# Optimization experiments

Hardware: AMD Instinct MI355X
Metric: run time of the kernel (lower is better)

Reference implementation:

```python
"""Hybrid decoder block: parallel head groups (HGRN2 gated linear recurrence + Mamba-2 SSD)
sharing one combined input projection and one output projection, sandwich RMSNorm around
the mixer and around a dense SwiGLU FFN.

Inputs : x (BATCH, SEQ, D_MODEL) float32 plus per-layer parameters stacked on a leading DEPTH axis.
Output : (BATCH, SEQ, D_MODEL)
"""
import math
import jax, jax.numpy as jnp
from jax import lax

D_MODEL = 2048
BATCH = 2
SEQ = 8192
DEPTH = 1

HG_HEADS = 8
HG_DK = 128
HG_DV = 128
HG_KEY = HG_HEADS * HG_DK
HG_VAL = HG_HEADS * HG_DV
HG_CHUNK = 64
SSD_HEADS = 16
SSD_HEADDIM = 64
SSD_WIDTH = SSD_HEADS * SSD_HEADDIM
SSD_GROUPS = 2
SSD_HPG = SSD_HEADS // SSD_GROUPS
SSD_STATE = 128
SSD_CONV = 4
SSD_CHUNK = 128
SSD_CONV_DIM = SSD_WIDTH + 2 * SSD_GROUPS * SSD_STATE
D_MIX = HG_VAL + SSD_WIDTH
D_FF = ((8 * D_MODEL + 3 * 256 - 1) // (3 * 256)) * 256
NORM_EPS = 1e-6
IN_SPLITS = (HG_KEY, HG_KEY, HG_VAL, HG_VAL, SSD_WIDTH, SSD_CONV_DIM, SSD_HEADS)
N_IN = HG_KEY * 2 + HG_VAL * 2 + SSD_WIDTH + SSD_CONV_DIM + SSD_HEADS


def _split_points():
    pts, acc = [], 0
    for s in IN_SPLITS[:-1]:
        acc += s
        pts.append(acc)
    return pts


def rms_norm(x, w):
    xf = x.astype(jnp.float32)
    y = xf * lax.rsqrt(jnp.mean(xf * xf, axis=-1, keepdims=True) + NORM_EPS)
    return (y * w.astype(jnp.float32)).astype(x.dtype)


def group_rms_norm(x, w, n_groups):
    xf = x.astype(jnp.float32)
    shp = xf.shape
    xg = xf.reshape(shp[:-1] + (n_groups, shp[-1] // n_groups))
    xg = xg * lax.rsqrt(jnp.mean(xg * xg, axis=-1, keepdims=True) + NORM_EPS)
    return xg.reshape(shp) * w.astype(jnp.float32)


def hgrn2_mixer(q_raw, f_raw, i_in, g_in, lb, norm_w):
    """HGRN2: f = lb + (1-lb) sigmoid(.), S_t = diag(f_t) S_{t-1} + (1-f_t) i_t^T, o_t = S_t^T q_t.
    Chunkwise: exact pairwise intra-chunk decays, state carried across chunks by lax.scan."""
    bsz, seqlen, _ = q_raw.shape
    nc = seqlen // HG_CHUNK
    q = jax.nn.silu(q_raw.astype(jnp.float32)) * (HG_DK ** -0.5)
    forget = lb + (1.0 - lb) * jax.nn.sigmoid(f_raw.astype(jnp.float32))
    log_f = jnp.log(forget)
    k = 1.0 - forget
    v = i_in.astype(jnp.float32)

    def to_chunks(t, d):
        return t.reshape(bsz, nc, HG_CHUNK, HG_HEADS, d).transpose(1, 0, 3, 2, 4)

    causal = jnp.tril(jnp.ones((HG_CHUNK, HG_CHUNK), dtype=bool))

    def step(S, inp):
        qc, kc, vc, gc = inp
        b = jnp.cumsum(gc, axis=2)
        rel = jnp.where(causal[:, :, None], b[:, :, :, None, :] - b[:, :, None, :, :], -jnp.inf)
        scores = jnp.sum(qc[:, :, :, None, :] * kc[:, :, None, :, :] * jnp.exp(rel), axis=-1)
        o = (jnp.einsum('bhts,bhsv->bhtv', scores, vc)
             + jnp.einsum('bhtk,bhkv->bhtv', qc * jnp.exp(b), S))
        b_last = b[:, :, -1, :]
        S_new = (S * jnp.exp(b_last)[..., None]
                 + jnp.einsum('bhsk,bhsv->bhkv', kc * jnp.exp(b_last[:, :, None, :] - b), vc))
        return S_new, o

    S0 = jnp.zeros((bsz, HG_HEADS, HG_DK, HG_DV), jnp.float32)
    _, o = lax.scan(step, S0, (to_chunks(q, HG_DK), to_chunks(k, HG_DK),
                               to_chunks(v, HG_DV), to_chunks(log_f, HG_DK)))
    o = o.transpose(1, 0, 3, 2, 4).reshape(bsz, seqlen, HG_VAL)
    o = group_rms_norm(o, norm_w, HG_HEADS) * jax.nn.silu(g_in.astype(jnp.float32))
    return o.astype(q_raw.dtype)


def causal_depthwise_conv(u, w, b):
    ch = u.shape[-1]
    out = lax.conv_general_dilated(u, w[:, None, :].astype(u.dtype), window_strides=(1,),
                                   padding=[(SSD_CONV - 1, 0)],
                                   dimension_numbers=('NWC', 'WIO', 'NWC'),
                                   feature_group_count=ch)
    return out + b.astype(u.dtype)


def ssd_chunked(x, a, Bm, Cm):
    """Mamba-2 SSD with scalar per-head decay, chunked form.
    x (B,L,G,Hg,P) already multiplied by dt; a (B,L,G,Hg) = dt*A; Bm, Cm (B,L,G,N)."""
    bsz, seqlen = x.shape[:2]
    nc = seqlen // SSD_CHUNK
    x = x.reshape(bsz, nc, SSD_CHUNK, SSD_GROUPS, SSD_HPG, SSD_HEADDIM)
    a = a.reshape(bsz, nc, SSD_CHUNK, SSD_GROUPS, SSD_HPG)
    Bm = Bm.reshape(bsz, nc, SSD_CHUNK, SSD_GROUPS, SSD_STATE)
    Cm = Cm.reshape(bsz, nc, SSD_CHUNK, SSD_GROUPS, SSD_STATE)
    a_cs = jnp.cumsum(a, axis=2)
    tril = jnp.tril(jnp.ones((SSD_CHUNK, SSD_CHUNK), dtype=bool))
    seg = jnp.where(tril[:, :, None, None], a_cs[:, :, :, None] - a_cs[:, :, None, :], -jnp.inf)
    decay_in = jnp.exp(seg)
    cb = jnp.einsum('bctgn,bcsgn->bctsg', Cm, Bm)
    y_diag = jnp.einsum('bctsgh,bcsghp->bctghp', cb[..., None] * decay_in, x)
    decay_states = jnp.exp(a_cs[:, :, -1:] - a_cs)
    states = jnp.einsum('bcsgn,bcsghp->bcghpn', Bm, x * decay_states[..., None])
    states = jnp.concatenate([jnp.zeros_like(states[:, :1]), states], axis=1)
    chunk_tot = jnp.pad(a_cs[:, :, -1], ((0, 0), (1, 0), (0, 0), (0, 0)))
    cs2 = jnp.cumsum(chunk_tot, axis=1)
    trilc = jnp.tril(jnp.ones((nc + 1, nc + 1), dtype=bool))
    seg_c = jnp.where(trilc[:, :, None, None], cs2[:, :, None] - cs2[:, None, :], -jnp.inf)
    new_states = jnp.einsum('bzcgh,bcghpn->bzghpn', jnp.exp(seg_c), states)
    prev = new_states[:, :-1]
    y_off = jnp.einsum('bctgn,bcghpn->bctghp', Cm, prev) * jnp.exp(a_cs)[..., None]
    return (y_diag + y_off).reshape(bsz, seqlen, SSD_GROUPS, SSD_HPG, SSD_HEADDIM)


def ssd_mixer(z, xbc, dt_raw, conv_w, conv_b, dt_bias, a_log, d_skip, norm_w):
    bsz, seqlen, _ = z.shape
    xbc = jax.nn.silu(causal_depthwise_conv(xbc, conv_w, conv_b)).astype(jnp.float32)
    xs = xbc[..., :SSD_WIDTH].reshape(bsz, seqlen, SSD_GROUPS, SSD_HPG, SSD_HEADDIM)
    Bm = xbc[..., SSD_WIDTH:SSD_WIDTH + SSD_GROUPS * SSD_STATE].reshape(bsz, seqlen, SSD_GROUPS, SSD_STATE)
    Cm = xbc[..., SSD_WIDTH + SSD_GROUPS * SSD_STATE:].reshape(bsz, seqlen, SSD_GROUPS, SSD_STATE)
    dt = jax.nn.softplus(dt_raw.astype(jnp.float32) + dt_bias.astype(jnp.float32))
    dt = dt.reshape(bsz, seqlen, SSD_GROUPS, SSD_HPG)
    A = -jnp.exp(a_log.astype(jnp.float32)).reshape(SSD_GROUPS, SSD_HPG)
    y = ssd_chunked(xs * dt[..., None], dt * A, Bm, Cm)
    y = y + d_skip.astype(jnp.float32).reshape(SSD_GROUPS, SSD_HPG)[:, :, None] * xs
    y = y.reshape(bsz, seqlen, SSD_WIDTH)
    y = group_rms_norm(y * jax.nn.silu(z.astype(jnp.float32)), norm_w, SSD_GROUPS)
    return y.astype(z.dtype)


def setup_inputs(seed: int = 0) -> dict:
    key = jax.random.key(seed)
    ks = jax.random.split(key, 20)
    f32 = jnp.float32

    def nrm(k, shape, scale):
        return jax.random.normal(k, shape, f32) * scale

    x = nrm(ks[0], (BATCH, SEQ, D_MODEL), 1.0)
    pre_mix_norm_w = 1.0 + nrm(ks[1], (DEPTH, D_MODEL), 0.02)
    w_in = nrm(ks[2], (DEPTH, D_MODEL, N_IN), D_MODEL ** -0.5)
    lb_logits = nrm(ks[3], (DEPTH + 1, HG_KEY), 0.5)
    conv_w = nrm(ks[4], (DEPTH, SSD_CONV, SSD_CONV_DIM), SSD_CONV ** -0.5)
    conv_b = nrm(ks[5], (DEPTH, SSD_CONV_DIM), 0.02)
    dt0 = jnp.exp(jax.random.uniform(ks[6], (DEPTH, SSD_HEADS), f32, math.log(1e-3), math.log(1e-1)))
    dt_bias = dt0 + jnp.log(-jnp.expm1(-dt0))
    a_log = jnp.log(jax.random.uniform(ks[7], (DEPTH, SSD_HEADS), f32, 1.0, 16.0))
    d_skip = 1.0 + nrm(ks[8], (DEPTH, SSD_HEADS), 0.1)
    hgrn_norm_w = 1.0 + nrm(ks[9], (DEPTH, HG_VAL), 0.02)
    ssd_norm_w = 1.0 + nrm(ks[10], (DEPTH, SSD_WIDTH), 0.02)
    w_out = nrm(ks[11], (DEPTH, D_MIX, D_MODEL), D_MIX ** -0.5)
    post_mix_norm_w = 1.0 + nrm(ks[12], (DEPTH, D_MODEL), 0.02)
    pre_ffn_norm_w = 1.0 + nrm(ks[13], (DEPTH, D_MODEL), 0.02)
    w_gate = nrm(ks[14], (DEPTH, D_MODEL, D_FF), D_MODEL ** -0.5)
    w_up = nrm(ks[15], (DEPTH, D_MODEL, D_FF), D_MODEL ** -0.5)
    w_down = nrm(ks[16], (DEPTH, D_FF, D_MODEL), D_FF ** -0.5)
    post_ffn_norm_w = 1.0 + nrm(ks[17], (DEPTH, D_MODEL), 0.02)
    return {"x": x, "pre_mix_norm_w": pre_mix_norm_w, "w_in": w_in, "lb_logits": lb_logits,
            "conv_w": conv_w, "conv_b": conv_b, "dt_bias": dt_bias, "a_log": a_log,
            "d_skip": d_skip, "hgrn_norm_w": hgrn_norm_w, "ssd_norm_w": ssd_norm_w,
            "w_out": w_out, "post_mix_norm_w": post_mix_norm_w, "pre_ffn_norm_w": pre_ffn_norm_w,
            "w_gate": w_gate, "w_up": w_up, "w_down": w_down, "post_ffn_norm_w": post_ffn_norm_w}


def reference(x, pre_mix_norm_w, w_in, lb_logits, conv_w, conv_b, dt_bias, a_log, d_skip,
              hgrn_norm_w, ssd_norm_w, w_out, post_mix_norm_w, pre_ffn_norm_w,
              w_gate, w_up, w_down, post_ffn_norm_w):
    lb_all = jnp.cumsum(jax.nn.softmax(lb_logits.astype(jnp.float32), axis=0), axis=0)
    split_pts = _split_points()
    for l in range(DEPTH):
        h = rms_norm(x, pre_mix_norm_w[l])
        proj = jnp.einsum('bld,dn->bln', h, w_in[l])
        q_raw, f_raw, i_in, g_in, z, xbc, dt_raw = jnp.split(proj, split_pts, axis=-1)
        o_a = hgrn2_mixer(q_raw, f_raw, i_in, g_in, lb_all[l], hgrn_norm_w[l])
        o_b = ssd_mixer(z, xbc, dt_raw, conv_w[l], conv_b[l], dt_bias[l], a_log[l],
                        d_skip[l], ssd_norm_w[l])
        mix = jnp.einsum('blm,md->bld', jnp.concatenate([o_a, o_b], axis=-1), w_out[l])
        x = x + rms_norm(mix, post_mix_norm_w[l])
        h = rms_norm(x, pre_ffn_norm_w[l])
        hid = jax.nn.silu(jnp.einsum('bld,df->blf', h, w_gate[l])) * jnp.einsum('bld,df->blf', h, w_up[l])
        ff = jnp.einsum('blf,fd->bld', hid, w_down[l])
        x = x + rms_norm(ff, post_ffn_norm_w[l])
    return x
```

## Files before the change

### kernel.hip

```cpp
#include <hip/hip_runtime.h>
#include <hip/hip_cooperative_groups.h>
#include <cstdio>
#include <cstdint>
namespace cg = cooperative_groups;
namespace pg8 {
#define PG8_LAS __attribute__((address_space(3)))
typedef unsigned short bf16_t;
typedef short bf16x8 __attribute__((ext_vector_type(8)));
typedef float f32x4 __attribute__((ext_vector_type(4)));
typedef unsigned u32x4 __attribute__((ext_vector_type(4)));
constexpr int BM = 256, BK = 64, HALF = 128, HTB = HALF * BK * 2  , STAGE_BYTES = 8 * HTB, NXCD = 8, WGM = 8;

__host__ __device__ __forceinline__ int lds_byte(int r, int c) { const int st = (r >> 4) * 2 + (c >> 5), rr = r & 15, cc = c & 31, ob = rr * 64 + cc * 2; return st * 1024 + (ob ^ (((ob >> 9) & 1) << 5)); }
__host__ __device__ __forceinline__ void stage_rc(int b, int& R, int& C) { const int st = b / 1024, sb = b % 1024, swz = sb ^ (((sb >> 9) & 1) << 5); R = (st >> 1) * 16 + swz / 64; C = (st & 1) * 32 + (swz % 64) / 2; }
__host__ __device__ __forceinline__ int perm32(int rho) { const int n = rho >> 4, i = rho & 15; return 8 * (i >> 2) + 4 * n + (i & 3); }

struct Unit { int pm, pn; };
struct Gemm { const bf16_t* A; const bf16_t* Bt; int M, N, K; };

struct StaticOrder {
    int nM, nN, nwg, G, c;
    __host__ __device__ void init(int M, int N, int G_, int c_) { nM = M / BM; nN = N / BM; nwg = nM * nN; G = G_; c = c_; }
    __host__ __device__ bool next(int i, Unit& u) const {
        const long L = (long)i * G + c; if (L >= nwg) return false;
// ... 84 lines not shown
        PG8_STAGE(PG8_SB(1, 0), cB + kstep, voffB); PG8_STAGE(PG8_SA(1, 0), cA + kstep, voffA); PG8_STAGE(PG8_SB(1, 1), cB + hstep + kstep, voffB);
        PG8_WAIT_V(6); PG8_BAR;
    } else {
        PG8_STAGE(PG8_SB(0, 0), cB, voffB); PG8_STAGE(PG8_SA(0, 0), cA, voffA); PG8_STAGE(PG8_SB(0, 1), cB + hstep, voffB); PG8_STAGE(PG8_SA(0, 1), cA + hstep, voffA);
        if (wr == 1) PG8_BAR;
        PG8_WAIT_V(4); PG8_BAR;
        PG8_STAGE(PG8_SB(1, 0), cB + kstep, voffB); PG8_STAGE(PG8_SA(1, 0), cA + kstep, voffA); PG8_STAGE(PG8_SB(1, 1), cB + hstep + kstep, voffB);
        PG8_WAIT_V(6); PG8_BAR;
    }
    for (;;) {
        const bool has_next = S.next(ui + 1, nxt);
        const char* nA = has_next ? (const char*)g.A + (size_t)nxt.pm * tstep : cA; const char* nB = has_next ? (const char*)g.Bt + (size_t)nxt.pn * tstep : cB;
        for (int t = 0; t < nt; t += 2) {
            const bool last = (t == nt - 2);
            const char* a1 = cA + (size_t)(t + 1) * kstep;
            const char* a2 = last ? nA : cA + (size_t)(t + 2) * kstep; const char* b2 = last ? nB : cB + (size_t)(t + 2) * kstep;
            const char* a3 = a2 + kstep; const char* b3 = b2 + kstep;
            if (last && has_next) S.a_ready(nxt);
            if constexpr (SP2) {
            PG8_LDB(B0, 0, 0); PG8_LDB(B1, 0, 1); PG8_SCHED; PG8_LDA(At, 0, 0); PG8_STAGE(PG8_SA(1, 1), a1 + hstep, voffA);
            PG8_WAIT_V(8); PG8_WAIT_L(0); PG8_BAR; PG8_MMA(0, 0, At, B0); PG8_MMA(0, 1, At, B1); PG8_BAR; PG8_SCHED;
            PG8_LDA(At, 0, 1); PG8_STAGE(PG8_SB(0, 0), b2, voffB); PG8_STAGE(PG8_SB(0, 1), b2 + hstep, voffB); PG8_STAGE(PG8_SA(0, 0), a2, voffA);
            PG8_WAIT_V(8); PG8_WAIT_L(0); PG8_BAR; PG8_MMA(1, 0, At, B0); PG8_MMA(1, 1, At, B1); PG8_BAR; PG8_SCHED;
            PG8_LDB(B0, 1, 0); PG8_LDB(B1, 1, 1); PG8_SCHED; PG8_LDA(At, 1, 0); PG8_STAGE(PG8_SA(0, 1), a2 + hstep, voffA);
            PG8_WAIT_V(8); PG8_WAIT_L(0); PG8_BAR; PG8_MMA(0, 0, At, B0); PG8_MMA(0, 1, At, B1); PG8_BAR; PG8_SCHED;
            PG8_LDA(At, 1, 1); PG8_STAGE(PG8_SB(1, 0), b3, voffB); PG8_STAGE(PG8_SB(1, 1), b3 + hstep, voffB); PG8_STAGE(PG8_SA(1, 0), a3, voffA);
            PG8_WAIT_V(8); PG8_WAIT_L(0); PG8_BAR; PG8_MMA(1, 0, At, B0); PG8_MMA(1, 1, At, B1); PG8_BAR; PG8_SCHED;
            } else {
            PG8_LDB(B0, 0, 0); PG8_SCHED; PG8_LDA(At, 0, 0); PG8_STAGE(PG8_SA(1, 1), a1 + hstep, voffA);
            PG8_WAIT_L(8); PG8_BAR; PG8_WAIT_L(0); PG8_MMA(0, 0, At, B0); PG8_BAR; PG8_SCHED;
            PG8_LDB(B1, 0, 1); PG8_STAGE(PG8_SB(0, 0), b2, voffB);
            PG8_BAR; PG8_WAIT_L(0); PG8_MMA(0, 1, At, B1); PG8_BAR;
            PG8_LDA(At, 0, 1); PG8_STAGE(PG8_SA(0, 0), a2, voffA);
            PG8_BAR; PG8_WAIT_L(0); PG8_MMA(1, 0, At, B0); PG8_BAR; PG8_SCHED;
            PG8_STAGE(PG8_SB(0, 1), b2 + hstep, voffB);
            PG8_WAIT_V(6); PG8_BAR; PG8_MMA(1, 1, At, B1); PG8_BAR;
            PG8_LDB(B0, 1, 0); PG8_SCHED; PG8_LDA(At, 1, 0); PG8_STAGE(PG8_SA(0, 1), a2 + hstep, voffA);
            PG8_WAIT_L(8); PG8_BAR; PG8_WAIT_L(0); PG8_MMA(0, 0, At, B0); PG8_BAR; PG8_SCHED;
            PG8_LDB(B1, 1, 1); PG8_STAGE(PG8_SB(1, 0), b3, voffB);
            PG8_BAR; PG8_WAIT_L(0); PG8_MMA(0, 1, At, B1); PG8_BAR;
            PG8_LDA(At, 1, 1); PG8_STAGE(PG8_SA(1, 0), a3, voffA);
            PG8_BAR; PG8_WAIT_L(0); PG8_MMA(1, 0, At, B0); PG8_BAR; PG8_SCHED;
            PG8_STAGE(PG8_SB(1, 1), b3 + hstep, voffB);
            PG8_WAIT_V(6); PG8_BAR; PG8_MMA(1, 1, At, B1); PG8_BAR;
            }
        }
        if constexpr (ALIGN_EPI) { if (wr == 0) PG8_BAR; }
        if constexpr (!Epi::AFTER_DRAIN) { E(acc, cur, wr, wc, fr, fq); S.done(cur); }
        if (!has_next) break;
#pragma unroll
        for (int a = 0; a < 2; ++a)
#pragma unroll
            for (int b = 0; b < 2; ++b)
#pragma unroll
                for (int m = 0; m < 4; ++m)
#pragma unroll
                    for (int n = 0; n < 2; ++n) acc[a][b][m][n] = (f32x4){0.f, 0.f, 0.f, 0.f};
        cur = nxt; cA = nA; cB = nB; ++ui;
        if constexpr (ALIGN_EPI) { if (wr == 1) PG8_BAR; }
    }
    PG8_WAIT_V(0);
    if constexpr (!ALIGN_EPI) { if (wr == 0) PG8_BAR; }
    PG8_BAR;
    if constexpr (Epi::AFTER_DRAIN) { E.fused(acc, cur, wr, wc, fr, fq, lds, wid, lane); S.done(cur); }
#undef PG8_SA
#undef PG8_SB
#undef PG8_STAGE
#undef PG8_LDA
#undef PG8_LDB
#undef PG8_MMA
#undef PG8_WAIT_V
#undef PG8_WAIT_L
#undef PG8_BAR
#undef PG8_SCHED
}
}

constexpr int BATCH = 2, SEQ = 8192, M = BATCH * SEQ, D = 2048;
constexpr int NIN = 6672, NINP = 6912, DFF = 5632, NGU = 2 * DFF;
constexpr int C_Q = 0, C_F = 1024, C_I = 2048, C_G = 3072, C_Z = 4096, C_XBC = 5120, C_DT = 6656;
constexpr int XBC_W = 1536;
constexpr float EPS = 1e-6f;
constexpr size_t MiB = 1u << 20;
constexpr size_t WS_WIN = 1 * MiB;
constexpr size_t WS_WOUT = 28 * MiB;
constexpr size_t WS_WGU = 36 * MiB;
constexpr size_t WS_WDN = 80 * MiB;
constexpr size_t WS_XN = 102 * MiB;
constexpr size_t WS_PROJ = 166 * MiB;
constexpr size_t WS_ST = 382 * MiB;
constexpr size_t WS_DEC = 478 * MiB;
constexpr size_t WS_END = 480 * MiB;
constexpr int LDS_BYTES = 147456;

#define LAS __attribute__((address_space(3)))
typedef unsigned short bf16;
typedef float f32x4 __attribute__((ext_vector_type(4)));
typedef unsigned u32x4 __attribute__((ext_vector_type(4)));
#define LDS_WAIT() asm volatile("s_waitcnt lgkmcnt(0)" ::: "memory")
__device__ __forceinline__ float bf2f(unsigned short u) { return __uint_as_float(((unsigned)u) << 16); }
__device__ __forceinline__ unsigned f2bf(float f) { unsigned u = __float_as_uint(f); return (u + 0x7fffu + ((u >> 16) & 1u)) >> 16; }
__device__ __forceinline__ unsigned pk2(float lo, float hi) { return f2bf(lo) | (f2bf(hi) << 16); }
__device__ __forceinline__ float bflo(unsigned w) { return __uint_as_float(w << 16); }
__device__ __forceinline__ float bfhi(unsigned w) { return __uint_as_float(w & 0xffff0000u); }
__device__ __forceinline__ float wave_sum(float v) {
#pragma unroll
    for (int o = 1; o < 64; o <<= 1) v += __shfl_xor(v, o);
    return v;
}
__device__ __forceinline__ float sigm(float x) { return 1.0f / (1.0f + __expf(-x)); }
__device__ __forceinline__ float silu(float x) { return x / (1.0f + __expf(-x)); }

struct Params {
    const float *x, *pre_mix_w, *w_in, *lb_logits, *conv_w, *conv_b, *dt_bias, *a_log, *d_skip, *hgrn_nw, *ssd_nw, *w_out, *post_mix_w, *pre_ffn_w, *w_gate, *w_up, *w_down, *post_ffn_w;
    float* out; unsigned char* ws;
};

__device__ __forceinline__ void transpose_item(const float* W, int K, int N, bf16* WT, int k0, int n0, int rowb, LAS float* scr, int lane) {
    const int n_in = n0 + (lane & 31);
#pragma unroll 8
    for (int i = 0; i < 32; ++i) { const int kk = 2 * i + (lane >> 5); scr[kk * 33 + (lane & 31)] = (n_in < N) ? W[(size_t)(k0 + kk) * N + n_in] : 0.f; }
    LDS_WAIT();
    const int c = lane & 7;
#pragma unroll
    for (int j = 0; j < 4; ++j) { const int n = (lane >> 3) + 8 * j; const LAS float* s = scr + (8 * c) * 33 + n;
        u32x4 o; o.x = pk2(s[0 * 33], s[1 * 33]); o.y = pk2(s[2 * 33], s[3 * 33]); o.z = pk2(s[4 * 33], s[5 * 33]); o.w = pk2(s[6 * 33], s[7 * 33]);
        *(u32x4*)(WT + (size_t)(rowb + n) * K + k0 + 8 * c) = o; }
    LDS_WAIT();
}
__device__ __forceinline__ void rms_row_to_bf16(const float* xrow, const float* w, bf16* orow, int lane) {
    f32x4 v[8]; float ss = 0.f;
#pragma unroll
    for (int j = 0; j < 4; ++j) { const int base = 8 * (lane + 64 * j); v[2 * j] = *(const f32x4*)(xrow + base); v[2 * j + 1] = *(const f32x4*)(xrow + base + 4);
        const f32x4 a = v[2 * j], b = v[2 * j + 1]; ss += (a.x * a.x + a.y * a.y) + (a.z * a.z + a.w * a.w) + (b.x * b.x + b.y * b.y) + (b.z * b.z + b.w * b.w); }
    const float r = rsqrtf(wave_sum(ss) * (1.0f / D) + EPS);
#pragma unroll
    for (int j = 0; j < 4; ++j) { const int base = 8 * (lane + 64 * j); const f32x4 w0 = *(const f32x4*)(w + base), w1 = *(const f32x4*)(w + base + 4); const f32x4 a = v[2 * j], b = v[2 * j + 1];
        u32x4 o; o.x = pk2(a.x * r * w0.x, a.y * r * w0.y); o.y = pk2(a.z * r * w0.z, a.w * r * w0.w); o.z = pk2(b.x * r * w1.x, b.y * r * w1.y); o.w = pk2(b.z * r * w1.z, b.w * r * w1.w);
        *(u32x4*)(orow + base) = o; }
}

__device__ __forceinline__ void naive_hgrn(LAS unsigned char* lds, const Params& p, int bh) {
    const int tid = threadIdx.x, lane = tid & 63, wave = tid >> 6, quarter = tid >> 7, v = tid & 127;
    const int b = bh >> 3, h = bh & 7;
    const bf16* proj = (const bf16*)(p.ws + WS_PROJ); bf16* mixin = (bf16*)(p.ws + WS_XN);
    LAS float* fq = (LAS float*)lds; LAS float* qq = fq + 2048; LAS float* part = qq + 2048;
    float S[32];
#pragma unroll
    for (int i = 0; i < 32; ++i) S[i] = 0.f;
    for (int t0 = 0; t0 < SEQ; t0 += 16) {
        const size_t rowb = (size_t)b * SEQ + t0;
        for (int e = tid; e < 2048; e += 512) { const int tt = e >> 7, k = e & 127; const bf16* pr = proj + (rowb + tt) * NINP + h * 128 + k;
            const float qr = bf2f(pr[C_Q]), fr = bf2f(pr[C_F]); const float l0 = p.lb_logits[h * 128 + k], l1 = p.lb_logits[1024 + h * 128 + k]; const float lb = 1.0f / (1.0f + expf(l1 - l0));
            fq[e] = lb + (1.0f - lb) * sigm(fr); qq[e] = silu(qr) * 0.08838834764831845f; }
        __syncthreads();
        for (int tt = 0; tt < 16; ++tt) { const float iv = bf2f(proj[(rowb + tt) * NINP + C_I + h * 128 + v]); float acc = 0.f;
#pragma unroll
            for (int kk = 0; kk < 32; ++kk) { const float f = fq[tt * 128 + quarter * 32 + kk]; S[kk] = f * S[kk] + (1.0f - f) * iv; acc += S[kk] * qq[tt * 128 + quarter * 32 + kk]; }
            part[(quarter * 16 + tt) * 128 + v] = acc; }
        __syncthreads();
        for (int tt = 2 * wave; tt < 2 * wave + 2; ++tt) {
            float o0 = 0.f, o1 = 0.f;
#pragma unroll
            for (int q = 0; q < 4; ++q) { o0 += part[(q * 16 + tt) * 128 + lane]; o1 += part[(q * 16 + tt) * 128 + 64 + lane]; }
            const float r = rsqrtf(wave_sum(o0 * o0 + o1 * o1) * (1.0f / 128.0f) + EPS);
            const bf16* pr = proj + (rowb + tt) * NINP + C_G + h * 128; const float g0 = bf2f(pr[lane]), g1 = bf2f(pr[64 + lane]);
            bf16* mo = mixin + (rowb + tt) * 2048 + h * 128;
            mo[lane] = (bf16)f2bf(o0 * r * p.hgrn_nw[h * 128 + lane] * silu(g0)); mo[64 + lane] = (bf16)f2bf(o1 * r * p.hgrn_nw[h * 128 + 64 + lane] * silu(g1));
        }
        __syncthreads();
    }
}
__device__ __forceinline__ void naive_ssd(LAS unsigned char* lds, const Params& p, int bg) {
    const int tid = threadIdx.x, lane = tid & 63, wave = tid >> 6;
    const int b = bg >> 1, g = bg & 1, hh = wave, head = g * 8 + hh, pp = lane;
    const bf16* proj = (const bf16*)(p.ws + WS_PROJ); bf16* mixin = (bf16*)(p.ws + WS_XN);
    LAS float* Bs = (LAS float*)lds; LAS float* Cs = Bs + 2048; LAS float* xs = Cs + 2048; LAS float* yb = xs + 8192; LAS float* dtl = yb + 8192;
    float hst[128];
#pragma unroll
    for (int i = 0; i < 128; ++i) hst[i] = 0.f;
    const float A = -expf(p.a_log[head]), Dk = p.d_skip[head];
    for (int t0 = 0; t0 < SEQ; t0 += 16) {
        const size_t rowb = (size_t)b * SEQ + t0;
        for (int e = tid; e < 16 * 768; e += 512) { const int tt = e / 768, ch = e - tt * 768;
            const int col = ch < 512 ? g * 512 + ch : (ch < 640 ? 1024 + g * 128 + (ch - 512) : 1280 + g * 128 + (ch - 640));
            float acc = p.conv_b[col];
#pragma unroll
            for (int kk = 0; kk < 4; ++kk) { const int ts = t0 + tt - 3 + kk; if (ts >= 0) acc += p.conv_w[kk * XBC_W + col] * bf2f(proj[((size_t)b * SEQ + ts) * NINP + C_XBC + col]); }
            const float val = silu(acc);
            if (ch < 512) xs[tt * 512 + ch] = val; else if (ch < 640) Bs[tt * 128 + ch - 512] = val; else Cs[tt * 128 + ch - 640] = val; }
        if (tid < 128) { const int tt = tid >> 3, h8 = tid & 7; const float xr = bf2f(proj[(rowb + tt) * NINP + C_DT + g * 8 + h8]) + p.dt_bias[g * 8 + h8]; dtl[tid] = xr > 20.f ? xr : log1pf(expf(xr)); }
        __syncthreads();
        for (int tt = 0; tt < 16; ++tt) { const float dt = dtl[tt * 8 + hh], dA = expf(dt * A), xv = xs[tt * 512 + hh * 64 + pp], xdt = xv * dt; float y = 0.f;
#pragma unroll
            for (int n = 0; n < 128; ++n) { hst[n] = dA * hst[n] + xdt * Bs[tt * 128 + n]; y += Cs[tt * 128 + n] * hst[n]; }
            y += Dk * xv; const float z = bf2f(proj[(rowb + tt) * NINP + C_Z + head * 64 + pp]); yb[tt * 512 + hh * 64 + pp] = y * silu(z); }
        __syncthreads();
        for (int tt = 2 * wave; tt < 2 * wave + 2; ++tt) {
            float yv[8]; float ss = 0.f;
#pragma unroll
            for (int j = 0; j < 8; ++j) { yv[j] = yb[tt * 512 + lane + 64 * j]; ss += yv[j] * yv[j]; }
            const float r = rsqrtf(wave_sum(ss) * (1.0f / 512.0f) + EPS);
            bf16* mo = mixin + (rowb + tt) * 2048 + 1024 + g * 512;
#pragma unroll
            for (int j = 0; j < 8; ++j) mo[lane + 64 * j] = (bf16)f2bf(yv[j] * r * p.ssd_nw[g * 512 + lane + 64 * j]);
        }
        __syncthreads();
    }
}

constexpr size_t WS_ST_S = WS_ST + 64 * MiB;
constexpr size_t WS_DEC_S = WS_DEC + 1 * MiB;
typedef short bf16x8 __attribute__((ext_vector_type(8)));
typedef unsigned u32x2 __attribute__((ext_vector_type(2)));
__device__ __forceinline__ f32x4 mma_lds(const LAS bf16* A, int lda, const LAS bf16* Bt, int ldb, int K, f32x4 acc, int lane) {
    const int r = lane & 15, q = lane >> 4;
    for (int k0 = 0; k0 < K; k0 += 32) {
        const bf16x8 a = *(const LAS bf16x8*)(A + r * lda + k0 + 8 * q);
        const bf16x8 b = *(const LAS bf16x8*)(Bt + r * ldb + k0 + 8 * q);
        acc = __builtin_amdgcn_mfma_f32_16x16x32_bf16(a, b, acc, 0, 0, 0);
    }
    return acc;
}
__device__ __forceinline__ f32x4 mma_lds_glb(const LAS bf16* A, int lda, const bf16* Bt, int ldb, int K, f32x4 acc, int lane) {
// ... 165 lines not shown
                if (OUT) xsN[s * 72 + pp] = (bf16)f2bf(val); else xv *= __expf(alast - acs[hh * 128 + s]);
                if (i & 1) w[i >> 1] = pk2(prev, xv); else prev = xv; }
            LAS u32x4* dst = (LAS u32x4*)(xT + pp * 136 + tb); dst[0] = (u32x4){w[0], w[1], w[2], w[3]}; dst[1] = (u32x4){w[4], w[5], w[6], w[7]};
        }
        if (OUT) {
            LAS bf16* W = Bn;
#pragma unroll
            for (int n8 = 0; n8 < 8; ++n8)
#pragma unroll
                for (int j = 0; j < 4; ++j) { const int t = 16 * wave + 4 * q + j, s = 16 * n8 + r;
                    const float val = (s <= t) ? cb[n8][j] * __expf(acs[hh * 128 + t] - acs[hh * 128 + s]) : 0.f; W[t * 136 + s] = (bf16)f2bf(val); }
        }
        __syncthreads();
        if (OUT) {
            const bf16* prevS = (const bf16*)(p.ws + WS_ST_S) + (size_t)((b * 16 + head) * 64 + c) * 8192; const float Dk = p.d_skip[head];
#pragma unroll 1
            for (int c4 = 0; c4 < 4; ++c4) {
                const f32x4 accd = mma_lds(Bn + 16 * wave * 136, 136, xT + 16 * c4 * 136, 136, 128, (f32x4){0.f, 0.f, 0.f, 0.f}, lane);
                const f32x4 acco = mma_lds_glb(Cn + 16 * wave * 136, 136, prevS + (size_t)(16 * c4) * 128, 128, 128, (f32x4){0.f, 0.f, 0.f, 0.f}, lane);
#pragma unroll
                for (int j = 0; j < 4; ++j) { const int t = 16 * wave + 4 * q + j, pcol = 16 * c4 + r;
                    float y = accd[j] + __expf(acs[hh * 128 + t]) * acco[j] + Dk * bf2f(xsN[t * 72 + pcol]);
                    const float z = bf2f(proj[(row0 + t) * NINP + C_Z + head * 64 + pcol]); y *= silu(z); ssq[j] += y * y;
                    mixin[(row0 + t) * 2048 + 1024 + g * 512 + hh * 64 + pcol] = (bf16)f2bf(y * p.ssd_nw[g * 512 + hh * 64 + pcol]); }
            }
        } else {
            bf16* Lst = (bf16*)(p.ws + WS_ST_S) + (size_t)((b * 16 + head) * 64 + c) * 8192;
#pragma unroll
            for (int c4 = 0; c4 < 4; ++c4) {
                const f32x4 acc = mma_lds(Cn + 16 * wave * 136, 136, xT + 16 * c4 * 136, 136, 128, (f32x4){0.f, 0.f, 0.f, 0.f}, lane);
                *(u32x2*)(Lst + (16 * c4 + r) * 128 + 16 * wave + 4 * q) = (u32x2){pk2(acc[0], acc[1]), pk2(acc[2], acc[3])};
            }
        }
        __syncthreads();
    }
    if (OUT) {
#pragma unroll
        for (int j = 0; j < 4; ++j) { float s = ssq[j]; s += __shfl_xor(s, 1); s += __shfl_xor(s, 2); s += __shfl_xor(s, 4); s += __shfl_xor(s, 8); if (r == 0) red[16 * wave + 4 * q + j] = rsqrtf(s * (1.0f / 512.0f) + EPS); }
        __syncthreads();
        for (int e = tid; e < 128 * 64; e += 512) { const int t = e >> 6, c8 = e & 63; const float rs = red[t];
            u32x4* ptr = (u32x4*)(mixin + (row0 + t) * 2048 + 1024 + g * 512 + 8 * c8); u32x4 w = *ptr;
            w.x = pk2(bflo(w.x) * rs, bfhi(w.x) * rs); w.y = pk2(bflo(w.y) * rs, bfhi(w.y) * rs); w.z = pk2(bflo(w.z) * rs, bfhi(w.z) * rs); w.w = pk2(bflo(w.w) * rs, bfhi(w.w) * rs); *ptr = w; }
        __syncthreads();
    }
}

__device__ __forceinline__ void state_scan(const Params& p, int gt, int GT) {
    for (int e = gt; e < 131072; e += GT) {
        if (e < 65536) {
            const int bh = e >> 12, off4 = e & 4095;
            bf16* st = (bf16*)(p.ws + WS_ST) + (size_t)bh * 128 * 16384 + off4 * 4; const float* dec = (const float*)(p.ws + WS_DEC) + (size_t)bh * 128 * 128 + (off4 & 31) * 4;
            f32x4 S = (f32x4){0.f, 0.f, 0.f, 0.f};
            for (int c0 = 0; c0 < 128; c0 += 8) {
                u32x2 L[8]; f32x4 d[8];
#pragma unroll
                for (int i = 0; i < 8; ++i) { L[i] = *(const u32x2*)(st + (size_t)(c0 + i) * 16384); d[i] = *(const f32x4*)(dec + (c0 + i) * 128); }
#pragma unroll
                for (int i = 0; i < 8; ++i) { *(u32x2*)(st + (size_t)(c0 + i) * 16384) = (u32x2){pk2(S.x, S.y), pk2(S.z, S.w)};
                    S.x = d[i].x * S.x + bflo(L[i].x); S.y = d[i].y * S.y + bfhi(L[i].x); S.z = d[i].z * S.z + bflo(L[i].y); S.w = d[i].w * S.w + bfhi(L[i].y); }
            }
        } else {
            const int e2 = e - 65536, bhd = e2 >> 11, off4 = e2 & 2047;
            bf16* st = (bf16*)(p.ws + WS_ST_S) + (size_t)bhd * 64 * 8192 + off4 * 4; const float* dec = (const float*)(p.ws + WS_DEC_S) + bhd * 64;
            f32x4 S = (f32x4){0.f, 0.f, 0.f, 0.f};
            for (int c0 = 0; c0 < 64; c0 += 8) {
                u32x2 L[8]; float d[8];
#pragma unroll
                for (int i = 0; i < 8; ++i) { L[i] = *(const u32x2*)(st + (size_t)(c0 + i) * 8192); d[i] = dec[c0 + i]; }
#pragma unroll
                for (int i = 0; i < 8; ++i) { *(u32x2*)(st + (size_t)(c0 + i) * 8192) = (u32x2){pk2(S.x, S.y), pk2(S.z, S.w)};
                    S.x = d[i] * S.x + bflo(L[i].x); S.y = d[i] * S.y + bfhi(L[i].x); S.z = d[i] * S.z + bflo(L[i].y); S.w = d[i] * S.w + bfhi(L[i].y); }
            }
        }
    }
}

#ifndef MIX_MODE
#define MIX_MODE 1
#endif
__global__ void __launch_bounds__(512) fwd_kernel(Params p) {
    extern __shared__ __attribute__((aligned(16))) unsigned char lds_raw[];
    LAS unsigned char* lds = (LAS unsigned char*)lds_raw;
    cg::grid_group grid = cg::this_grid();
    const int tid = threadIdx.x, lane = tid & 63, wave = __builtin_amdgcn_readfirstlane(tid >> 6);
    const int G = gridDim.x, gw = blockIdx.x * 8 + wave, NGW = G * 8;
    bf16* WIN = (bf16*)(p.ws + WS_WIN); bf16* WOUT = (bf16*)(p.ws + WS_WOUT); bf16* WGU = (bf16*)(p.ws + WS_WGU); bf16* WDN = (bf16*)(p.ws + WS_WDN);
    bf16* XN = (bf16*)(p.ws + WS_XN); bf16* PROJ = (bf16*)(p.ws + WS_PROJ); bf16* HID = (bf16*)(p.ws + WS_PROJ); bf16* MIXO = (bf16*)(p.ws + WS_ST); bf16* FF = (bf16*)(p.ws + WS_ST);

    {
        LAS float* scr = (LAS float*)(lds + wave * 16384);
        constexpr int I_IN = 32 * (NINP / 32), I_OUT = 32 * (D / 32), I_G = 32 * (DFF / 32), I_DN = (DFF / 64) * (D / 32);
        constexpr int NITEMS = I_IN + I_OUT + 2 * I_G + I_DN;
        for (int it = gw; it < NITEMS; it += NGW) {
            int r = it;
            if (r < I_IN) { const int nb = NINP / 32, kb = r / nb, n0 = 32 * (r % nb); transpose_item(p.w_in, D, NIN, WIN, 64 * kb, n0, n0, scr, lane); continue; } r -= I_IN;
            if (r < I_OUT) { const int nb = D / 32, kb = r / nb, n0 = 32 * (r % nb); transpose_item(p.w_out, D, D, WOUT, 64 * kb, n0, n0, scr, lane); continue; } r -= I_OUT;
            if (r < I_G) { const int nb = DFF / 32, kb = r / nb, n0 = 32 * (r % nb); transpose_item(p.w_gate, D, DFF, WGU, 64 * kb, n0, 256 * (n0 >> 7) + (n0 & 127), scr, lane); continue; } r -= I_G;
            if (r < I_G) { const int nb = DFF / 32, kb = r / nb, n0 = 32 * (r % nb); transpose_item(p.w_up, D, DFF, WGU, 64 * kb, n0, 256 * (n0 >> 7) + 128 + (n0 & 127), scr, lane); continue; } r -= I_G;
            { const int nb = D / 32, kb = r / nb, n0 = 32 * (r % nb); transpose_item(p.w_down, DFF, D, WDN, 64 * kb, n0, n0, scr, lane); }
        }
        for (int m = gw; m < M; m += NGW) rms_row_to_bf16(p.x + (size_t)m * D, p.pre_mix_w, XN + (size_t)m * D, lane);
    }
    grid.sync();
    {
        pg8::Gemm g{XN, WIN, M, NINP, D}; pg8::StaticOrder S; S.init(M, NINP, G, (int)blockIdx.x); pg8::EpiBf16 E{PROJ, NINP};
        pg8::gemm_phase<pg8::EpiBf16, pg8::StaticOrder, true, true>(lds, g, S, E);
    }
    grid.sync();
    if (MIX_MODE != 0) {
        if (MIX_MODE != 3) for (int u = blockIdx.x; u < 256; u += G) ssd_unit<false>(lds, p, u);
        if (MIX_MODE != 2) for (int u = blockIdx.x; u < 2048; u += G) hgrn_unit<false>(lds, p, u);
        grid.sync();
        state_scan(p, (int)blockIdx.x * 512 + tid, G * 512);
        grid.sync();
        if (MIX_MODE != 3) for (int u = blockIdx.x; u < 256; u += G) ssd_unit<true>(lds, p, u);
        if (MIX_MODE != 2) for (int u = blockIdx.x; u < 2048; u += G) hgrn_unit<true>(lds, p, u);
    }
    if (MIX_MODE == 0 || MIX_MODE == 3) { if (blockIdx.x < 16) naive_hgrn(lds, p, (int)blockIdx.x); }
    if (MIX_MODE == 0 || MIX_MODE == 2) { if (blockIdx.x >= 16 && blockIdx.x < 20) naive_ssd(lds, p, (int)blockIdx.x - 16); }
    grid.sync();
    {
        pg8::Gemm g{XN, WOUT, M, D, D}; pg8::StaticOrder S; S.init(M, D, G, (int)blockIdx.x); pg8::EpiBf16 E{MIXO, D};
        pg8::gemm_phase<pg8::EpiBf16, pg8::StaticOrder, true, true>(lds, g, S, E);
    }
    grid.sync();
    for (int m = gw; m < M; m += NGW) {
        const float* xr = p.x + (size_t)m * D; const bf16* mr = MIXO + (size_t)m * D; float* orow = p.out + (size_t)m * D; bf16* xn = XN + (size_t)m * D;
        u32x4 mw[4]; float ss = 0.f;
#pragma unroll
        for (int j = 0; j < 4; ++j) { mw[j] = *(const u32x4*)(mr + 8 * (lane + 64 * j));
            const float a0 = bflo(mw[j].x), a1 = bfhi(mw[j].x), a2 = bflo(mw[j].y), a3 = bfhi(mw[j].y), a4 = bflo(mw[j].z), a5 = bfhi(mw[j].z), a6 = bflo(mw[j].w), a7 = bfhi(mw[j].w);
            ss += (a0 * a0 + a1 * a1) + (a2 * a2 + a3 * a3) + (a4 * a4 + a5 * a5) + (a6 * a6 + a7 * a7); }
        const float r1 = rsqrtf(wave_sum(ss) * (1.0f / D) + EPS);
        f32x4 x1[8]; float ss1 = 0.f;
#pragma unroll
        for (int j = 0; j < 4; ++j) { const int base = 8 * (lane + 64 * j);
            const f32x4 xa = *(const f32x4*)(xr + base), xb = *(const f32x4*)(xr + base + 4), wa = *(const f32x4*)(p.post_mix_w + base), wb = *(const f32x4*)(p.post_mix_w + base + 4);
            f32x4 a, b2;
            a.x = xa.x + bflo(mw[j].x) * r1 * wa.x; a.y = xa.y + bfhi(mw[j].x) * r1 * wa.y; a.z = xa.z + bflo(mw[j].y) * r1 * wa.z; a.w = xa.w + bfhi(mw[j].y) * r1 * wa.w;
            b2.x = xb.x + bflo(mw[j].z) * r1 * wb.x; b2.y = xb.y + bfhi(mw[j].z) * r1 * wb.y; b2.z = xb.z + bflo(mw[j].w) * r1 * wb.z; b2.w = xb.w + bfhi(mw[j].w) * r1 * wb.w;
            x1[2 * j] = a; x1[2 * j + 1] = b2; *(f32x4*)(orow + base) = a; *(f32x4*)(orow + base + 4) = b2;
            ss1 += (a.x * a.x + a.y * a.y) + (a.z * a.z + a.w * a.w) + (b2.x * b2.x + b2.y * b2.y) + (b2.z * b2.z + b2.w * b2.w); }
        const float r2 = rsqrtf(wave_sum(ss1) * (1.0f / D) + EPS);
#pragma unroll
        for (int j = 0; j < 4; ++j) { const int base = 8 * (lane + 64 * j); const f32x4 w0 = *(const f32x4*)(p.pre_ffn_w + base), w1 = *(const f32x4*)(p.pre_ffn_w + base + 4); const f32x4 a = x1[2 * j], b2 = x1[2 * j + 1];
            u32x4 o; o.x = pk2(a.x * r2 * w0.x, a.y * r2 * w0.y); o.y = pk2(a.z * r2 * w0.z, a.w * r2 * w0.w); o.z = pk2(b2.x * r2 * w1.x, b2.y * r2 * w1.y); o.w = pk2(b2.z * r2 * w1.z, b2.w * r2 * w1.w);
            *(u32x4*)(xn + base) = o; }
    }
    grid.sync();
    {
        pg8::Gemm g{XN, WGU, M, NGU, D}; pg8::StaticOrder S; S.init(M, NGU, G, (int)blockIdx.x); pg8::EpiSwiglu E{HID, DFF};
        pg8::gemm_phase<pg8::EpiSwiglu, pg8::StaticOrder, true, true>(lds, g, S, E);
    }
    grid.sync();
    {
        pg8::Gemm g{HID, WDN, M, D, DFF}; pg8::StaticOrder S; S.init(M, D, G, (int)blockIdx.x); pg8::EpiBf16 E{FF, D};
        pg8::gemm_phase<pg8::EpiBf16, pg8::StaticOrder, true, true>(lds, g, S, E);
    }
    grid.sync();
    for (int m = gw; m < M; m += NGW) {
        const bf16* fr = FF + (size_t)m * D; float* orow = p.out + (size_t)m * D;
        u32x4 mw[4]; float ss = 0.f;
#pragma unroll
        for (int j = 0; j < 4; ++j) { mw[j] = *(const u32x4*)(fr + 8 * (lane + 64 * j));
            const float a0 = bflo(mw[j].x), a1 = bfhi(mw[j].x), a2 = bflo(mw[j].y), a3 = bfhi(mw[j].y), a4 = bflo(mw[j].z), a5 = bfhi(mw[j].z), a6 = bflo(mw[j].w), a7 = bfhi(mw[j].w);
            ss += (a0 * a0 + a1 * a1) + (a2 * a2 + a3 * a3) + (a4 * a4 + a5 * a5) + (a6 * a6 + a7 * a7); }
        const float r1 = rsqrtf(wave_sum(ss) * (1.0f / D) + EPS);
#pragma unroll
        for (int j = 0; j < 4; ++j) { const int base = 8 * (lane + 64 * j);
            const f32x4 xa = *(const f32x4*)(orow + base), xb = *(const f32x4*)(orow + base + 4), wa = *(const f32x4*)(p.post_ffn_w + base), wb = *(const f32x4*)(p.post_ffn_w + base + 4);
            f32x4 a, b2;
            a.x = xa.x + bflo(mw[j].x) * r1 * wa.x; a.y = xa.y + bfhi(mw[j].x) * r1 * wa.y; a.z = xa.z + bflo(mw[j].y) * r1 * wa.z; a.w = xa.w + bfhi(mw[j].y) * r1 * wa.w;
            b2.x = xb.x + bflo(mw[j].z) * r1 * wb.x; b2.y = xb.y + bfhi(mw[j].z) * r1 * wb.y; b2.z = xb.z + bflo(mw[j].w) * r1 * wb.z; b2.w = xb.w + bfhi(mw[j].w) * r1 * wb.w;
            *(f32x4*)(orow + base) = a; *(f32x4*)(orow + base + 4) = b2; }
    }
}

extern "C" void kernel_launch(void* const* d_in, const int* in_sizes, int n_in, void* d_out, int out_size, void* d_ws, size_t ws_size, hipStream_t stream) {
    static int grid = 0;
    if (grid == 0) {
        if (n_in != 18 || in_sizes[0] != M * D || out_size != M * D || ws_size < WS_END) { fprintf(stderr, "kernel_launch: unexpected shapes (n_in %d, in0 %d, out %d, ws %zu)\n", n_in, n_in > 0 ? in_sizes[0] : -1, out_size, ws_size); grid = -1; return; }
        int dev = 0, cus = 0, per_cu = 0;
        if (hipGetDevice(&dev) != hipSuccess || hipDeviceGetAttribute(&cus, hipDeviceAttributeMultiprocessorCount, dev) != hipSuccess) { grid = -1; return; }
        if (hipFuncSetAttribute((const void*)fwd_kernel, hipFuncAttributeMaxDynamicSharedMemorySize, LDS_BYTES) != hipSuccess) { fprintf(stderr, "kernel_launch: hipFuncSetAttribute failed\n"); grid = -1; return; }
        if (hipOccupancyMaxActiveBlocksPerMultiprocessor(&per_cu, (const void*)fwd_kernel, 512, LDS_BYTES) != hipSuccess || per_cu < 1) { fprintf(stderr, "kernel_launch: occupancy query says %d\n", per_cu); per_cu = 1; }
        (void)hipGetLastError();
        grid = cus;
    }
    if (grid < 0) return;
    Params p{};
    p.x = (const float*)d_in[0]; p.pre_mix_w = (const float*)d_in[1]; p.w_in = (const float*)d_in[2]; p.lb_logits = (const float*)d_in[3]; p.conv_w = (const float*)d_in[4]; p.conv_b = (const float*)d_in[5];
    p.dt_bias = (const float*)d_in[6]; p.a_log = (const float*)d_in[7]; p.d_skip = (const float*)d_in[8]; p.hgrn_nw = (const float*)d_in[9]; p.ssd_nw = (const float*)d_in[10]; p.w_out = (const float*)d_in[11];
    p.post_mix_w = (const float*)d_in[12]; p.pre_ffn_w = (const float*)d_in[13]; p.w_gate = (const float*)d_in[14]; p.w_up = (const float*)d_in[15]; p.w_down = (const float*)d_in[16]; p.post_ffn_w = (const float*)d_in[17];
    p.out = (float*)d_out; p.ws = (unsigned char*)d_ws;
    void* args[] = {&p};
    hipError_t e = hipLaunchCooperativeKernel((const void*)fwd_kernel, dim3(grid), dim3(512), args, LDS_BYTES, stream);
    if (e != hipSuccess) fprintf(stderr, "kernel_launch: cooperative launch failed: %s (grid %d)\n", hipGetErrorString(e), grid);
}
```

Baseline: 2.337 ms.

## Replace cooperative grid.sync with hierarchical per-XCD atomic barrier

Swaps every cg grid.sync for a custom two-level barrier. Blocks first arrive on a per-XCD counter, then one leader per XCD arrives on a top-level counter and releases its local blocks through a generation word. The aim is to cut the cost of cross-die atomics in the eight grid-wide syncs of the persistent kernel. It adds a hipMemsetAsync of the control area before each launch, spin loops with a timeout escape, and relies on correct release/acquire fencing, any of which could add overhead or break memory ordering.

```diff
diff --git a/kernel.hip b/kernel.hip
--- a/kernel.hip
+++ b/kernel.hip
@@ -190,6 +190,7 @@
 constexpr int XBC_W = 1536;
 constexpr float EPS = 1e-6f;
 constexpr size_t MiB = 1u << 20;
+constexpr size_t WS_CTL = 0, CTL_ZERO_BYTES = 65536;
 constexpr size_t WS_WIN = 1 * MiB;
 constexpr size_t WS_WOUT = 28 * MiB;
 constexpr size_t WS_WGU = 36 * MiB;
@@ -248,6 +249,73 @@
         *(u32x4*)(orow + base) = o; }
 }
 
+#define XB_TMO      128
+#define XB_XCNT(j)  (256  + 64 * (j))
+#define XB_XSUB(j)  (1280 + 64 * (j))
+#define XB_XGEN(j)  (2304 + 64 * (j))
+#define XB_TOP      3328
+#define XB_TOPGEN   3392
+#define XCD_BAR_WORDS 3456
+#define XB_SPIN_CAP (1u << 18)
+
+__device__ __forceinline__ unsigned xb_ld(unsigned* p)              { return __hip_atomic_load(p, __ATOMIC_RELAXED, __HIP_MEMORY_SCOPE_AGENT); }
+__device__ __forceinline__ unsigned xb_add(unsigned* p, unsigned v) { return __hip_atomic_fetch_add(p, v, __ATOMIC_RELAXED, __HIP_MEMORY_SCOPE_AGENT); }
+__device__ __forceinline__ unsigned xb_xcc_id() { return (unsigned)__builtin_amdgcn_s_getreg((3 << 11) | 20) & 0xFu; }
+#define XB_SPIN(cond, bar) do { unsigned _sp = 0; while (cond) { __builtin_amdgcn_s_sleep(1); \
+    if ((++_sp & 255u) == 0u) { if (xb_ld(&(bar)[XB_TMO])) break; if (_sp > XB_SPIN_CAP) { atomicAdd(&(bar)[XB_TMO], 1u); break; } } } } while (0)
+
+struct XcdBarrier {
+    unsigned* bar; unsigned x;
+    volatile LAS unsigned* st;
+};
+
+__device__ __forceinline__ XcdBarrier xcd_barrier_post(unsigned* bar, volatile LAS unsigned* st) {
+    XcdBarrier b; b.bar = bar; b.x = xb_xcc_id(); b.st = st;
+    if (threadIdx.x == 0) (void)xb_add(&bar[XB_XCNT(b.x)], 1u);
+    return b;
+}
+__device__ __forceinline__ void xcd_barrier_complete(unsigned* bar, unsigned x, unsigned& nloc, unsigned& nx) {
+    const unsigned G = gridDim.x * gridDim.y * gridDim.z;
+    unsigned sum, cnt, mine, sp = 0u;
+    for (;;) {
+        sum = 0u; cnt = 0u; mine = 0u;
+#pragma unroll
+        for (unsigned j = 0; j < 16; ++j) { const unsigned c = xb_ld(&bar[XB_XCNT(j)]); sum += c; cnt += (c > 0u) ? 1u : 0u; mine = (j == x) ? c : mine; }
+        if (sum == G) break;
+        __builtin_amdgcn_s_sleep(1);
+        if ((++sp & 255u) == 0u) { if (xb_ld(&bar[XB_TMO])) break; if (sp > XB_SPIN_CAP) { atomicAdd(&bar[XB_TMO], 1u); break; } }
+    }
+    nloc = mine > 0u ? mine : 1u; nx = cnt > 0u ? cnt : 1u;
+}
+
+__device__ __forceinline__ void xcd_barrier(const XcdBarrier& b) {
+    asm volatile("s_waitcnt vmcnt(0)" ::: "memory");
+    __syncthreads();
+    if (threadIdx.x == 0) {
+        unsigned* bar = b.bar;
+        __builtin_amdgcn_s_waitcnt(0);
+        unsigned nloc = b.st[0], nx = b.st[1];
+        if (nloc == 0u) { xcd_barrier_complete(bar, b.x, nloc, nx); b.st[0] = nloc; b.st[1] = nx; }
+        const unsigned old = xb_add(&bar[XB_XSUB(b.x)], 1u);
+        const unsigned gen = old / nloc;
+        if (old + 1u == (gen + 1u) * nloc) {
+            __builtin_amdgcn_fence(__ATOMIC_RELEASE, "agent");
+            asm volatile("s_waitcnt vmcnt(0)" ::: "memory");
+            const unsigned og = xb_add(&bar[XB_TOP], 1u);
+            const unsigned tg = og / nx;
+            if (og + 1u == (tg + 1u) * nx) xb_add(&bar[XB_TOPGEN], 1u);
+            else XB_SPIN(xb_ld(&bar[XB_TOPGEN]) == tg, bar);
+            __builtin_amdgcn_fence(__ATOMIC_ACQUIRE, "agent");
+            xb_add(&bar[XB_XGEN(b.x)], 1u);
+            asm volatile("s_waitcnt vmcnt(0)" ::: "memory");
+        } else {
+            XB_SPIN(xb_ld(&bar[XB_XGEN(b.x)]) == gen, bar);
+            __builtin_amdgcn_fence(__ATOMIC_ACQUIRE, "agent");
+            asm volatile("s_waitcnt vmcnt(0)" ::: "memory");
+        }
+    }
+    __syncthreads();
+}
 __device__ __forceinline__ void naive_hgrn(LAS unsigned char* lds, const Params& p, int bh) {
     const int tid = threadIdx.x, lane = tid & 63, wave = tid >> 6, quarter = tid >> 7, v = tid & 127;
     const int b = bh >> 3, h = bh & 7;
@@ -579,6 +647,11 @@
     extern __shared__ __attribute__((aligned(16))) unsigned char lds_raw[];
     LAS unsigned char* lds = (LAS unsigned char*)lds_raw;
     cg::grid_group grid = cg::this_grid();
+    volatile LAS unsigned* bst = (volatile LAS unsigned*)(lds + LDS_BYTES - 64);
+    if (threadIdx.x < 2) bst[threadIdx.x] = 0u;
+    __syncthreads();
+    const XcdBarrier xbar = xcd_barrier_post((unsigned*)(p.ws + WS_CTL), bst);
+#define GSYNC() xcd_barrier(xbar)
     const int tid = threadIdx.x, lane = tid & 63, wave = __builtin_amdgcn_readfirstlane(tid >> 6);
     const int G = gridDim.x, gw = blockIdx.x * 8 + wave, NGW = G * 8;
     bf16* WIN = (bf16*)(p.ws + WS_WIN); bf16* WOUT = (bf16*)(p.ws + WS_WOUT); bf16* WGU = (bf16*)(p.ws + WS_WGU); bf16* WDN = (bf16*)(p.ws + WS_WDN);
@@ -603,24 +676,24 @@
         pg8::Gemm g{XN, WIN, M, NINP, D}; pg8::StaticOrder S; S.init(M, NINP, G, (int)blockIdx.x); pg8::EpiBf16 E{PROJ, NINP};
         pg8::gemm_phase<pg8::EpiBf16, pg8::StaticOrder, true, true>(lds, g, S, E);
     }
-    grid.sync();
+    GSYNC();
     if (MIX_MODE != 0) {
         if (MIX_MODE != 3) for (int u = blockIdx.x; u < 256; u += G) ssd_unit<false>(lds, p, u);
         if (MIX_MODE != 2) for (int u = blockIdx.x; u < 2048; u += G) hgrn_unit<false>(lds, p, u);
-        grid.sync();
+        GSYNC();
         state_scan(p, (int)blockIdx.x * 512 + tid, G * 512);
-        grid.sync();
+        GSYNC();
         if (MIX_MODE != 3) for (int u = blockIdx.x; u < 256; u += G) ssd_unit<true>(lds, p, u);
         if (MIX_MODE != 2) for (int u = blockIdx.x; u < 2048; u += G) hgrn_unit<true>(lds, p, u);
     }
     if (MIX_MODE == 0 || MIX_MODE == 3) { if (blockIdx.x < 16) naive_hgrn(lds, p, (int)blockIdx.x); }
     if (MIX_MODE == 0 || MIX_MODE == 2) { if (blockIdx.x >= 16 && blockIdx.x < 20) naive_ssd(lds, p, (int)blockIdx.x - 16); }
-    grid.sync();
+    GSYNC();
     {
         pg8::Gemm g{XN, WOUT, M, D, D}; pg8::StaticOrder S; S.init(M, D, G, (int)blockIdx.x); pg8::EpiBf16 E{MIXO, D};
         pg8::gemm_phase<pg8::EpiBf16, pg8::StaticOrder, true, true>(lds, g, S, E);
     }
-    grid.sync();
+    GSYNC();
     for (int m = gw; m < M; m += NGW) {
         const float* xr = p.x + (size_t)m * D; const bf16* mr = MIXO + (size_t)m * D; float* orow = p.out + (size_t)m * D; bf16* xn = XN + (size_t)m * D;
         u32x4 mw[4]; float ss = 0.f;
@@ -644,17 +717,17 @@
             u32x4 o; o.x = pk2(a.x * r2 * w0.x, a.y * r2 * w0.y); o.y = pk2(a.z * r2 * w0.z, a.w * r2 * w0.w); o.z = pk2(b2.x * r2 * w1.x, b2.y * r2 * w1.y); o.w = pk2(b2.z * r2 * w1.z, b2.w * r2 * w1.w);
             *(u32x4*)(xn + base) = o; }
     }
-    grid.sync();
+    GSYNC();
     {
         pg8::Gemm g{XN, WGU, M, NGU, D}; pg8::StaticOrder S; S.init(M, NGU, G, (int)blockIdx.x); pg8::EpiSwiglu E{HID, DFF};
         pg8::gemm_phase<pg8::EpiSwiglu, pg8::StaticOrder, true, true>(lds, g, S, E);
     }
-    grid.sync();
+    GSYNC();
     {
         pg8::Gemm g{HID, WDN, M, D, DFF}; pg8::StaticOrder S; S.init(M, D, G, (int)blockIdx.x); pg8::EpiBf16 E{FF, D};
         pg8::gemm_phase<pg8::EpiBf16, pg8::StaticOrder, true, true>(lds, g, S, E);
     }
-    grid.sync();
+    GSYNC();
     for (int m = gw; m < M; m += NGW) {
         const bf16* fr = FF + (size_t)m * D; float* orow = p.out + (size_t)m * D;
         u32x4 mw[4]; float ss = 0.f;
@@ -690,6 +763,7 @@
     p.dt_bias = (const float*)d_in[6]; p.a_log = (const float*)d_in[7]; p.d_skip = (const float*)d_in[8]; p.hgrn_nw = (const float*)d_in[9]; p.ssd_nw = (const float*)d_in[10]; p.w_out = (const float*)d_in[11];
     p.post_mix_w = (const float*)d_in[12]; p.pre_ffn_w = (const float*)d_in[13]; p.w_gate = (const float*)d_in[14]; p.w_up = (const float*)d_in[15]; p.w_down = (const float*)d_in[16]; p.post_ffn_w = (const float*)d_in[17];
     p.out = (float*)d_out; p.ws = (unsigned char*)d_ws;
+    if (hipMemsetAsync(d_ws, 0, CTL_ZERO_BYTES, stream) != hipSuccess) { fprintf(stderr, "kernel_launch: memset failed\n"); return; }
     void* args[] = {&p};
     hipError_t e = hipLaunchCooperativeKernel((const void*)fwd_kernel, dim3(grid), dim3(512), args, LDS_BYTES, stream);
     if (e != hipSuccess) fprintf(stderr, "kernel_launch: cooperative launch failed: %s (grid %d)\n", hipGetErrorString(e), grid);
```

New measurement: 2.155 ms. 1.08x faster.
